# Kernel tuning notes

Hardware: AMD Instinct MI355X
Metric: run time of the kernel (lower is better)

The kernel has to match this reference:

```python
"""Hybrid decoder trunk: DEPTH layers, each a single sandwich-normalised mixer sub-layer with four parallel head groups.

Each layer computes
  h = RMSNorm_pre(x) @ W_in                 (one combined input projection, columns partitioned among all groups + SiLU gate path)
  A: sliding-window (128) grouped-query softmax attention with per-head sinks, NoPE, banded 128-blocks
  B: short gated conv  y = B * conv3(C * x_in)  (causal depthwise width-3)
  C: multi-head latent attention (low-rank q / kv compression, decoupled rotary key), causal, 128-query blocks
  D: stick-breaking attention (sigmoid breaks, log-space cumulative sums, strictly causal, NoPE), 128-query blocks
  y = concat_g RMSNorm_g(out_g) * silu(gate)
  x <- x + RMSNorm_post(y @ W_out)
Inputs: x (BATCH, SEQ, D_MODEL) float32, positions (BATCH, SEQ) int32, per-layer stacked weights.
Output: (BATCH, SEQ, D_MODEL).
"""
import jax, jax.numpy as jnp
from jax import lax
import numpy as np

D_MODEL = 1024
BATCH = 2
SEQ = 8192
DEPTH = 2

BLOCK = 128
NORM_EPS = 1e-6
SWA_WINDOW = 128
SWA_HEADS = 4
SWA_KV_HEADS = 2
SWA_HEAD_DIM = 64
CONV_WIDTH = 256
CONV_K = 3
MLA_HEADS = 4
MLA_Q_RANK = 256
MLA_KV_RANK = 128
MLA_NOPE_DIM = 64
MLA_ROPE_DIM = 32
MLA_V_DIM = 64
ROPE_THETA = 10000.0
SB_HEADS = 4
SB_HEAD_DIM = 64
GROUP_WIDTH = 256
N_GROUPS = 4
D_MIX = GROUP_WIDTH * N_GROUPS

A_Q = SWA_HEADS * SWA_HEAD_DIM
A_KV = SWA_KV_HEADS * SWA_HEAD_DIM
SB_W = SB_HEADS * SB_HEAD_DIM
IN_SIZES = (A_Q, A_KV, A_KV,
            CONV_WIDTH, CONV_WIDTH, CONV_WIDTH,
            MLA_Q_RANK, MLA_KV_RANK, MLA_ROPE_DIM,
            SB_W, SB_W, SB_W,
            D_MIX)
D_IN = int(sum(IN_SIZES))
SPLIT_IDX = [int(v) for v in np.cumsum(IN_SIZES)[:-1]]


def rmsnorm(x, g):
    x32 = x.astype(jnp.float32)
    y = x32 * lax.rsqrt(jnp.mean(x32 * x32, axis=-1, keepdims=True) + NORM_EPS)
    return (y * g.astype(jnp.float32)).astype(x.dtype)


def to_blocks(t):
    b, s = t.shape[:2]
    t = t.reshape((b, s // BLOCK, BLOCK) + t.shape[2:])
    return jnp.moveaxis(t, 1, 0)


def from_blocks(t):
    t = jnp.moveaxis(t, 0, 1)
    return t.reshape((t.shape[0], t.shape[1] * t.shape[2]) + t.shape[3:])


def rope(x, pos):
    half = x.shape[-1] // 2
    freqs = ROPE_THETA ** (-jnp.arange(half, dtype=jnp.float32) / half)
    ang = pos.astype(jnp.float32)[..., None] * freqs
    ang = ang.reshape(ang.shape[:2] + (1,) * (x.ndim - 3) + (half,))
    cos, sin = jnp.cos(ang), jnp.sin(ang)
    x32 = x.astype(jnp.float32)
    x1, x2 = x32[..., :half], x32[..., half:]
    return jnp.concatenate([x1 * cos - x2 * sin, x1 * sin + x2 * cos], axis=-1).astype(x.dtype)


def swa_sink_attention(q, k, v, sinks):
    b, s, h, d = q.shape
    kvh = k.shape[2]
    g = h // kvh
    nb = s // BLOCK
    qb = q.reshape(b, nb, BLOCK, kvh, g, d).astype(jnp.float32)
    kb = k.reshape(b, nb, BLOCK, kvh, d).astype(jnp.float32)
    vb = v.reshape(b, nb, BLOCK, kvh, d).astype(jnp.float32)
    prev = lambda t: jnp.concatenate([jnp.zeros_like(t[:, :1]), t[:, :-1]], axis=1)
    kk = jnp.concatenate([prev(kb), kb], axis=2)
    vv = jnp.concatenate([prev(vb), vb], axis=2)
    scores = jnp.einsum('bnqhgd,bnkhd->bnhgqk', qb, kk) * (d ** -0.5)
    qi = jnp.arange(BLOCK)[:, None]
    kj = jnp.arange(2 * BLOCK)[None, :]
    diff = qi + BLOCK - kj
    blk = jnp.arange(nb)[:, None, None]
    valid = (diff >= 0) & (diff < SWA_WINDOW) & (blk * BLOCK + kj - BLOCK >= 0)
    scores = jnp.where(valid[None, :, None, None], scores, -jnp.inf)
    sink = jnp.broadcast_to(sinks.astype(jnp.float32).reshape(1, 1, kvh, g, 1, 1), scores.shape[:-1] + (1,))
    probs = jax.nn.softmax(jnp.concatenate([scores, sink], axis=-1), axis=-1)[..., :-1]
    out = jnp.einsum('bnhgqk,bnkhd->bnqhgd', probs, vv)
    return out.reshape(b, s, h * d).astype(q.dtype)


def short_gated_conv(bg, cg, xin, conv_w, conv_b):
    u = cg * xin
    y = lax.conv_general_dilated(u, conv_w[:, None, :], window_strides=(1,),
                                 padding=[(CONV_K - 1, 0)],
                                 dimension_numbers=('NWC', 'WIO', 'NWC'),
                                 feature_group_count=u.shape[-1])
    return bg * (y + conv_b)


def causal_softmax_attention(q, k, v):
    b, s, h, dk = q.shape
    scale = dk ** -0.5
    kf = k.astype(jnp.float32)
    vf = v.astype(jnp.float32)
    kpos = jnp.arange(s)

    def step(args):
        qblk, i = args
        sc = jnp.einsum('bqhd,bkhd->bhqk', qblk.astype(jnp.float32), kf) * scale
        qpos = i * BLOCK + jnp.arange(BLOCK)
        sc = jnp.where(kpos[None, :] <= qpos[:, None], sc, -jnp.inf)
        p = jax.nn.softmax(sc, axis=-1)
        return jnp.einsum('bhqk,bkhd->bqhd', p, vf)

    out = lax.map(step, (to_blocks(q), jnp.arange(s // BLOCK)))
    return from_blocks(out).reshape(b, s, -1).astype(q.dtype)


def mla(cq, ckv, kr, pos, g_q, w_uq, g_kv, w_ukv):
    b, s, _ = cq.shape
    q = (rmsnorm(cq, g_q) @ w_uq).reshape(b, s, MLA_HEADS, MLA_NOPE_DIM + MLA_ROPE_DIM)
    q = jnp.concatenate([q[..., :MLA_NOPE_DIM], rope(q[..., MLA_NOPE_DIM:], pos)], axis=-1)
    kv = (rmsnorm(ckv, g_kv) @ w_ukv).reshape(b, s, MLA_HEADS, MLA_NOPE_DIM + MLA_V_DIM)
    k_nope, v = kv[..., :MLA_NOPE_DIM], kv[..., MLA_NOPE_DIM:]
    k_rope = jnp.broadcast_to(rope(kr, pos)[:, :, None, :], (b, s, MLA_HEADS, MLA_ROPE_DIM))
    k = jnp.concatenate([k_nope, k_rope], axis=-1)
    return causal_softmax_attention(q, k, v)


def stick_breaking_attention(q, k, v):
    b, s, h, d = q.shape
    scale = d ** -0.5
    kf = k.astype(jnp.float32)
    vf = v.astype(jnp.float32)
    kpos = jnp.arange(s)

    def step(args):
        qblk, i = args
        z = jnp.einsum('bqhd,bkhd->bhqk', qblk.astype(jnp.float32), kf) * scale
        qpos = i * BLOCK + jnp.arange(BLOCK)
        mask = kpos[None, :] < qpos[:, None]
        log_keep = jnp.where(mask, jax.nn.log_sigmoid(-z), 0.0)
        after = lax.cumsum(log_keep, axis=3, reverse=True) - log_keep
        a = jnp.where(mask, jnp.exp(jax.nn.log_sigmoid(z) + after), 0.0)
        return jnp.einsum('bhqk,bkhd->bqhd', a, vf)

    out = lax.map(step, (to_blocks(q), jnp.arange(s // BLOCK)))
    return from_blocks(out).reshape(b, s, -1).astype(q.dtype)


def hybrid_layer(x, pos, g_pre, w_in, sinks, conv_w, conv_b, g_cq, w_uq, g_ckv, w_ukv, g_grp, w_out, g_post):
    b, s, _ = x.shape
    h = rmsnorm(x, g_pre) @ w_in
    (a_q, a_k, a_v, b_b, b_c, b_x, c_q, c_kv, c_kr, d_q, d_k, d_v, gate) = jnp.split(h, SPLIT_IDX, axis=-1)
    ya = swa_sink_attention(a_q.reshape(b, s, SWA_HEADS, SWA_HEAD_DIM),
                            a_k.reshape(b, s, SWA_KV_HEADS, SWA_HEAD_DIM),
                            a_v.reshape(b, s, SWA_KV_HEADS, SWA_HEAD_DIM), sinks)
    yb = short_gated_conv(b_b, b_c, b_x, conv_w, conv_b)
    yc = mla(c_q, c_kv, c_kr, pos, g_cq, w_uq, g_ckv, w_ukv)
    yd = stick_breaking_attention(d_q.reshape(b, s, SB_HEADS, SB_HEAD_DIM),
                                  d_k.reshape(b, s, SB_HEADS, SB_HEAD_DIM),
                                  d_v.reshape(b, s, SB_HEADS, SB_HEAD_DIM))
    y = jnp.stack([ya, yb, yc, yd], axis=2)
    y = rmsnorm(y, g_grp.reshape(N_GROUPS, GROUP_WIDTH)).reshape(b, s, D_MIX)
    y = y * jax.nn.silu(gate)
    return x + rmsnorm(y @ w_out, g_post)


def setup_inputs(seed: int = 0) -> dict:
    key = jax.random.key(seed)
    ks = jax.random.split(key, 16)
    f32 = jnp.float32
    nrm = lambda k, shape, scale: jax.random.normal(k, shape, f32) * scale
    gain = lambda k, shape: 1.0 + 0.02 * jax.random.normal(k, shape, f32)
    x = jax.random.normal(ks[0], (BATCH, SEQ, D_MODEL), f32)
    positions = jnp.broadcast_to(jnp.arange(SEQ, dtype=jnp.int32)[None, :], (BATCH, SEQ))
    return {
        "x": x,
        "positions": positions,
        "norm_pre": gain(ks[1], (DEPTH, D_MODEL)),
        "w_in": nrm(ks[2], (DEPTH, D_MODEL, D_IN), D_MODEL ** -0.5),
        "attn_sinks": nrm(ks[3], (DEPTH, SWA_HEADS), 0.5),
        "conv_w": nrm(ks[4], (DEPTH, CONV_K, CONV_WIDTH), CONV_K ** -0.5),
        "conv_b": nrm(ks[5], (DEPTH, CONV_WIDTH), 0.01),
        "mla_q_norm": gain(ks[6], (DEPTH, MLA_Q_RANK)),
        "mla_w_uq": nrm(ks[7], (DEPTH, MLA_Q_RANK, MLA_HEADS * (MLA_NOPE_DIM + MLA_ROPE_DIM)), MLA_Q_RANK ** -0.5),
        "mla_kv_norm": gain(ks[8], (DEPTH, MLA_KV_RANK)),
        "mla_w_ukv": nrm(ks[9], (DEPTH, MLA_KV_RANK, MLA_HEADS * (MLA_NOPE_DIM + MLA_V_DIM)), MLA_KV_RANK ** -0.5),
        "group_norm": gain(ks[10], (DEPTH, D_MIX)),
        "w_out": nrm(ks[11], (DEPTH, D_MIX, D_MODEL), D_MIX ** -0.5),
        "norm_post": gain(ks[12], (DEPTH, D_MODEL)),
    }


def reference(x, positions, norm_pre, w_in, attn_sinks, conv_w, conv_b, mla_q_norm, mla_w_uq,
              mla_kv_norm, mla_w_ukv, group_norm, w_out, norm_post):
    for l in range(DEPTH):
        x = hybrid_layer(x, positions, norm_pre[l], w_in[l], attn_sinks[l], conv_w[l], conv_b[l],
                         mla_q_norm[l], mla_w_uq[l], mla_kv_norm[l], mla_w_ukv[l],
                         group_norm[l], w_out[l], norm_post[l])
    return x
```

## Files before the change

kernel.hip:

```cpp
#include <hip/hip_runtime.h>
#include <hip/hip_cooperative_groups.h>
#include <cstdio>
#include <cstdint>
#include <cmath>
namespace pg8 {
#define PG8_LAS __attribute__((address_space(3)))
typedef unsigned short bf16_t;
typedef short bf16x8 __attribute__((ext_vector_type(8)));
typedef float f32x4 __attribute__((ext_vector_type(4)));
typedef unsigned u32x4 __attribute__((ext_vector_type(4)));
constexpr int BM = 256, BK = 64, HALF = 128, HTB = HALF * BK * 2  , STAGE_BYTES = 8 * HTB, NXCD = 8, WGM = 8;

__host__ __device__ __forceinline__ int lds_byte(int r, int c) { const int st = (r >> 4) * 2 + (c >> 5), rr = r & 15, cc = c & 31, ob = rr * 64 + cc * 2; return st * 1024 + (ob ^ (((ob >> 9) & 1) << 5)); }
__host__ __device__ __forceinline__ void stage_rc(int b, int& R, int& C) { const int st = b / 1024, sb = b % 1024, swz = sb ^ (((sb >> 9) & 1) << 5); R = (st >> 1) * 16 + swz / 64; C = (st & 1) * 32 + (swz % 64) / 2; }
__host__ __device__ __forceinline__ int perm32(int rho) { const int n = rho >> 4, i = rho & 15; return 8 * (i >> 2) + 4 * n + (i & 3); }

struct Unit { int pm, pn; };
struct Gemm { const bf16_t* A; const bf16_t* Bt; int M, N, K; };

struct StaticOrder {
    int nM, nN, nwg, G, c;
    __host__ __device__ void init(int M, int N, int G_, int c_) { nM = M / BM; nN = N / BM; nwg = nM * nN; G = G_; c = c_; }
    __host__ __device__ bool next(int i, Unit& u) const {
        const long L = (long)i * G + c; if (L >= nwg) return false;
// ... 524 lines not shown
                p0 = MFMA32(k0, qf[s], p0); p1 = MFMA32(k1, qf[s], p1); }
            if (kt0 + 1 >= qb) {
                const int kb0 = 32 * kt0 + 8 * h;
#pragma unroll
                for (int i = 0; i < 16; ++i) { const int kv = kb0 + 16 * (i >> 3) + (i & 7); if (kv > q) p0[i] = -INFINITY; if (kv + 32 > q) p1[i] = -INFINITY; }
            }
            float ra_ = MX3(p0[0], p0[1], p1[0]), rb_ = MX3(p0[2], p0[3], p1[1]); ra_ = MX3(ra_, p1[2], p1[3]);
#pragma unroll
            for (int i = 4; i < 16; i += 4) { ra_ = MX3(ra_, p0[i], p0[i + 1]); rb_ = MX3(rb_, p0[i + 2], p0[i + 3]); ra_ = MX3(ra_, p1[i], p1[i + 1]); rb_ = MX3(rb_, p1[i + 2], p1[i + 3]); }
            const float rm = xh_max(fmaxf(ra_, rb_));
            if (first || __any(rm > 6.f)) {
                const float dl = first ? rm : fmaxf(rm, 0.f);
                m += dl;
#pragma unroll
                for (int i = 0; i < 16; ++i) { p0[i] -= dl; p1[i] -= dl; negm[i] = -m; }
                if (!first) { const float f = ex2(-dl); l *= f;
#pragma unroll
                    for (int i = 0; i < 16; ++i) { const float fi = __shfl(f, crow(i, h)); o0[i] *= fi; o1[i] *= fi; } }
                first = false;
            }
            float ls = 0.f;
#pragma unroll
            for (int i = 0; i < 16; ++i) { p0[i] = ex2(p0[i]); p1[i] = ex2(p1[i]); ls += p0[i] + p1[i]; }
            l += ls;
            float e[8];
#pragma unroll
            for (int ks = 0; ks < 4; ++ks) {
#pragma unroll
                for (int j = 0; j < 8; ++j) e[j] = (ks < 2) ? p0[8 * ks + j] : p1[8 * (ks - 2) + j];
                const bf16x8 pa = pack8(e);
                const bf16x8 v0 = *(const LAS bf16x8*)(tb + vfo + 32 * ks), v1 = *(const LAS bf16x8*)(tb + vfo + 32 * VP + 32 * ks);
                o0 = MFMA32(pa, v0, o0); o1 = MFMA32(pa, v1, o1);
            }
        }
        MLA_DMA_WAIT();
        __syncthreads();
    }
#undef MLA_DMA
#undef MLA_DMA_WAIT
    if (first) m = -1e30f;
    l = xh_sum(l);
    LAS float* mg = (LAS float*)(lds + MRG_OFF) + w4 * (34 * 64) + lane;
    if (kh == 1) {
#pragma unroll
        for (int i = 0; i < 16; ++i) { mg[i * 64] = o0[i]; mg[(16 + i) * 64] = o1[i]; }
        mg[32 * 64] = m; mg[33 * 64] = l;
    }
    __syncthreads();
    if (kh == 0) {
        const float mb = mg[32 * 64], lb = mg[33 * 64];
        const float mn = fmaxf(m, mb), fa = ex2(m - mn), fb = ex2(mb - mn), inv = 1.f / (l * fa + lb * fb), ga = fa * inv, gb = fb * inv;
        LAS bf16_t* stg = (LAS bf16_t*)(lds + wave * 4096);
        LAS bf16_t* sp = stg + (4 * h) * 64 + r;
#pragma unroll
        for (int i = 0; i < 16; ++i) { const float ra = __shfl(ga, crow(i, h)), rb = __shfl(gb, crow(i, h)); const int ro = ((i & 3) + 8 * (i >> 2)) * 64;
            sp[ro] = f2bf(o0[i] * ra + mg[i * 64] * rb); sp[ro + 32] = f2bf(o1[i] * ra + mg[(16 + i) * 64] * rb); }
        o_flush(stg, Y + ((size_t)b * SEQ + 32 * qb) * DM + 512 + hh * 64, DM, lane);
    }
    __syncthreads();
}

__device__ __forceinline__ void sb_unit(const bf16_t* __restrict__ Qrow0, int qpitch, const bf16_t* __restrict__ Kb, int kpitch, const bf16_t* __restrict__ VT,
                                        int qb, bf16_t* __restrict__ Orow0, int opitch, int lane, LAS bf16_t* stg) {
    const int r = lane & 31, h = lane >> 5;
    const int pr = (r & ~12) | ((r & 8) >> 1) | ((r & 4) << 1);
    bf16x8 qf[4];
#pragma unroll
    for (int s = 0; s < 4; ++s) qf[s] = *(const bf16x8*)(Qrow0 + (size_t)r * qpitch + 16 * s + 8 * h);
    f32x16 o0, o1;
#pragma unroll
    for (int i = 0; i < 16; ++i) { o0[i] = 0.f; o1[i] = 0.f; }
    float carry = 0.f;
    const int q = 32 * qb + r;
    const bf16_t* kp = Kb + (size_t)(32 * qb + pr) * kpitch + 8 * h;
    const bf16_t* vp = VT + (size_t)r * SEQ + 32 * qb + 8 * h;
    bf16x8 kf[4];
#pragma unroll
    for (int s = 0; s < 4; ++s) kf[s] = *(const bf16x8*)(kp + 16 * s);
    for (int kt = qb; kt >= 0; --kt) {
        bf16x8 kn[4];
        if (kt > 0) {
#pragma unroll
            for (int s = 0; s < 4; ++s) kn[s] = *(const bf16x8*)(kp - (size_t)32 * kpitch + 16 * s);
        } else {
#pragma unroll
            for (int s = 0; s < 4; ++s) kn[s] = kf[s];
        }
        const bf16x8 v00 = *(const bf16x8*)(vp), v01 = *(const bf16x8*)(vp + 32 * SEQ), v10 = *(const bf16x8*)(vp + 16), v11 = *(const bf16x8*)(vp + 32 * SEQ + 16);
        f32x16 p;
#pragma unroll
        for (int i = 0; i < 16; ++i) p[i] = 0.f;
#pragma unroll
        for (int s = 0; s < 4; ++s) p = MFMA32(kf[s], qf[s], p);
        const bool diag = (kt == qb);
        const int k0 = 32 * kt + 8 * h;
        float sfx[16];
#pragma unroll
        for (int i = 0; i < 16; ++i) {
            const float z = p[i];
            float L = -(fmaxf(z, 0.f) + lg2(1.f + ex2(-fabsf(z))));
            if (diag) { const int kv = k0 + 16 * (i >> 3) + (i & 7); if (!(kv < q)) L = 0.f; }
            sfx[i] = L;
        }
#pragma unroll
        for (int g = 0; g < 2; ++g)
#pragma unroll
            for (int j = 6; j >= 0; --j) sfx[8 * g + j] += sfx[8 * g + j + 1];
        const float T0 = sfx[0], T1 = sfx[8];
        const float TP0 = __shfl_xor(T0, 32), TP1 = __shfl_xor(T1, 32);
        const float off1 = (h ? 0.f : TP1) + carry, off0 = T1 + TP1 + (h ? 0.f : TP0) + carry;
        float e[16];
#pragma unroll
        for (int i = 0; i < 16; ++i) {
            float a = ex2(p[i] + sfx[i] + (i < 8 ? off0 : off1));
            if (diag) { const int kv = k0 + 16 * (i >> 3) + (i & 7); if (!(kv < q)) a = 0.f; }
            e[i] = a;
        }
        carry += (T0 + T1) + (TP0 + TP1);
        const bf16x8 pa0 = pack8(e), pa1 = pack8(e + 8);
        o0 = MFMA32(pa0, v00, o0); o1 = MFMA32(pa0, v01, o1);
        o0 = MFMA32(pa1, v10, o0); o1 = MFMA32(pa1, v11, o1);
        if (__all(carry < -150.f)) break;
#pragma unroll
        for (int s = 0; s < 4; ++s) kf[s] = kn[s];
        kp -= (size_t)32 * kpitch; vp -= 32;
    }
    LAS bf16_t* sp = stg + (4 * h) * 64 + r;
#pragma unroll
    for (int i = 0; i < 16; ++i) { const int ro = ((i & 3) + 8 * (i >> 2)) * 64; sp[ro] = f2bf(o0[i]); sp[ro + 32] = f2bf(o1[i]); }
    o_flush(stg, Orow0, opitch, lane);
}


constexpr int AKP = 144;
constexpr int SWA_NK = 384, SWA_VP = SWA_NK * 2 + 16, SWA_KB = SWA_NK * AKP;
constexpr int SB_NK = 448, SB_VP = SB_NK * 2 + 16, SB_KB = SB_NK * AKP;
constexpr int STG_OFF = 122880, MISC_OFF = STG_OFF + 8 * 4096;
static_assert(SWA_KB + 64 * SWA_VP <= STG_OFF && SB_KB + 64 * SB_VP <= STG_OFF && MISC_OFF + 1024 == LDS_BYTES, "window LDS map");
template <int NK, int VPB>
__device__ __forceinline__ void stage_kv64(const bf16_t* __restrict__ Kb, int kpitch, const bf16_t* __restrict__ VT, int key0, LAS unsigned char* lds, int tid) {
    constexpr int NCH = NK * 8 / 512, VC = NK / 8;
    u32x4 kr[NCH], vr[NCH];
#pragma unroll
    for (int i = 0; i < NCH; ++i) { const int c = tid + 512 * i, row = c >> 3, cc = c & 7; int key = key0 + row; key = key < 0 ? 0 : key;
        kr[i] = *(const u32x4*)(Kb + (size_t)key * kpitch + 8 * cc); }
#pragma unroll
    for (int i = 0; i < NCH; ++i) { const int c = tid + 512 * i, d = c / VC, cc = c - d * VC; int key = key0 + 8 * cc; key = key < 0 ? 0 : key;
        vr[i] = *(const u32x4*)(VT + (size_t)d * SEQ + key); }
#pragma unroll
    for (int i = 0; i < NCH; ++i) { const int c = tid + 512 * i, row = c >> 3, cc = c & 7; *(LAS u32x4*)(lds + row * AKP + 16 * cc) = kr[i]; }
#pragma unroll
    for (int i = 0; i < NCH; ++i) { const int c = tid + 512 * i, d = c / VC, cc = c - d * VC; *(LAS u32x4*)(lds + NK * AKP + d * VPB + 16 * cc) = vr[i]; }
}
__device__ __forceinline__ void swa_wave_lds(const bf16_t* __restrict__ Qrow0, int qpitch, const LAS unsigned char* lds, int qb, int kt_base, float sink2,
                                             bf16_t* __restrict__ Orow0, int opitch, int lane, LAS bf16_t* stg) {
    const int r = lane & 31, h = lane >> 5;
    const int pr = (r & ~12) | ((r & 8) >> 1) | ((r & 4) << 1);
    bf16x8 qf[4];
#pragma unroll
    for (int s = 0; s < 4; ++s) qf[s] = *(const bf16x8*)(Qrow0 + (size_t)r * qpitch + 16 * s + 8 * h);
    f32x16 o0, o1;
#pragma unroll
    for (int i = 0; i < 16; ++i) { o0[i] = 0.f; o1[i] = 0.f; }
    float m = -1e30f, l = 0.f;
    const int q = 32 * qb + r, kt_begin = qb - 4 > 0 ? qb - 4 : 0;
    for (int kt = kt_begin; kt <= qb; ++kt) {
        const int rel = kt - kt_base;
        const LAS unsigned char* kp = lds + (32 * rel + pr) * AKP + 16 * h;
        const LAS unsigned char* vp = lds + SWA_KB + r * SWA_VP + (32 * rel + 8 * h) * 2;
        f32x16 p;
#pragma unroll
        for (int i = 0; i < 16; ++i) p[i] = 0.f;
#pragma unroll
        for (int s = 0; s < 4; ++s) p = MFMA32(*(const LAS bf16x8*)(kp + 32 * s), qf[s], p);
        if (kt == qb || kt == qb - 4) {
            const int k0 = 32 * kt + 8 * h;
#pragma unroll
            for (int i = 0; i < 16; ++i) { const int kv = k0 + 16 * (i >> 3) + (i & 7); const bool ok = (kv <= q) && (kv > q - 128); if (!ok) p[i] = -INFINITY; }
        }
        float rm = MX3(p[0], p[1], p[2]);
#pragma unroll
        for (int i = 3; i < 15; i += 2) rm = MX3(rm, p[i], p[i + 1]);
        rm = xh_max(fmaxf(rm, p[15]));
        if (__any(rm > m + 6.f)) {
            const float mn = fmaxf(m, rm), f = ex2(m - mn); m = mn; l *= f;
#pragma unroll
            for (int i = 0; i < 16; ++i) { const float fi = __shfl(f, crow(i, h)); o0[i] *= fi; o1[i] *= fi; }
        }
        float e[16];
#pragma unroll
        for (int i = 0; i < 16; ++i) { e[i] = ex2(p[i] - m); l += e[i]; }
        const bf16x8 pa0 = pack8(e), pa1 = pack8(e + 8);
        o0 = MFMA32(pa0, *(const LAS bf16x8*)(vp), o0); o1 = MFMA32(pa0, *(const LAS bf16x8*)(vp + 32 * SWA_VP), o1);
        o0 = MFMA32(pa1, *(const LAS bf16x8*)(vp + 32), o0); o1 = MFMA32(pa1, *(const LAS bf16x8*)(vp + 32 * SWA_VP + 32), o1);
    }
    l = xh_sum(l);
    l += ex2(sink2 - m);
    const float inv = 1.f / l;
    LAS bf16_t* sp = stg + (4 * h) * 64 + r;
#pragma unroll
    for (int i = 0; i < 16; ++i) { const float fi = __shfl(inv, crow(i, h)); const int ro = ((i & 3) + 8 * (i >> 2)) * 64;
        sp[ro] = f2bf(o0[i] * fi); sp[ro + 32] = f2bf(o1[i] * fi); }
    o_flush(stg, Orow0, opitch, lane);
}
#define SB_STEP(KT_, V00_, V01_, V10_, V11_) do { \
        const bool diag = ((KT_) == qb); const int k0 = 32 * (KT_) + 8 * h; float sfx[16]; \
        _Pragma("unroll") for (int i = 0; i < 16; ++i) { const float z = p[i]; float L = -(fmaxf(z, 0.f) + lg2(1.f + ex2(-fabsf(z)))); \
            if (diag) { const int kv = k0 + 16 * (i >> 3) + (i & 7); if (!(kv < q)) L = 0.f; } sfx[i] = L; } \
        _Pragma("unroll") for (int g = 0; g < 2; ++g) _Pragma("unroll") for (int j = 6; j >= 0; --j) sfx[8 * g + j] += sfx[8 * g + j + 1]; \
        const float T0 = sfx[0], T1 = sfx[8]; const float TP0 = xh_other(T0, h), TP1 = xh_other(T1, h); \
        const float off1 = (h ? 0.f : TP1) + carry, off0 = T1 + TP1 + (h ? 0.f : TP0) + carry; float e[16]; \
        _Pragma("unroll") for (int i = 0; i < 16; ++i) { float a = ex2(p[i] + sfx[i] + (i < 8 ? off0 : off1)); \
            if (diag) { const int kv = k0 + 16 * (i >> 3) + (i & 7); if (!(kv < q)) a = 0.f; } e[i] = a; } \
        carry += (T0 + T1) + (TP0 + TP1); \
        const bf16x8 pa0 = pack8(e), pa1 = pack8(e + 8); \
        o0 = MFMA32(pa0, (V00_), o0); o1 = MFMA32(pa0, (V01_), o1); o0 = MFMA32(pa1, (V10_), o0); o1 = MFMA32(pa1, (V11_), o1); } while (0)
__device__ __forceinline__ void sb_wave_lds(const bf16_t* __restrict__ Qrow0, int qpitch, const LAS unsigned char* lds, const bf16_t* __restrict__ Kb, int kpitch,
                                            const bf16_t* __restrict__ VT, int qb, int kt_base, bf16_t* __restrict__ Orow0, int opitch, int lane, LAS bf16_t* stg) {
    const int r = lane & 31, h = lane >> 5;
    const int pr = (r & ~12) | ((r & 8) >> 1) | ((r & 4) << 1);
    bf16x8 qf[4];
#pragma unroll
    for (int s = 0; s < 4; ++s) qf[s] = *(const bf16x8*)(Qrow0 + (size_t)r * qpitch + 16 * s + 8 * h);
    f32x16 o0, o1;
#pragma unroll
    for (int i = 0; i < 16; ++i) { o0[i] = 0.f; o1[i] = 0.f; }
    float carry = 0.f;
    const int q = 32 * qb + r;
    const int kt_lo = kt_base > 0 ? kt_base : 0;
    bool done = false;
    int kt = qb;
    for (; kt >= kt_lo; --kt) {
        const int rel = kt - kt_base;
        const LAS unsigned char* kp = lds + (32 * rel + pr) * AKP + 16 * h;
        const LAS unsigned char* vp = lds + SB_KB + r * SB_VP + (32 * rel + 8 * h) * 2;
        f32x16 p;
#pragma unroll
        for (int i = 0; i < 16; ++i) p[i] = 0.f;
#pragma unroll
        for (int s = 0; s < 4; ++s) p = MFMA32(*(const LAS bf16x8*)(kp + 32 * s), qf[s], p);
        SB_STEP(kt, *(const LAS bf16x8*)(vp), *(const LAS bf16x8*)(vp + 32 * SB_VP), *(const LAS bf16x8*)(vp + 32), *(const LAS bf16x8*)(vp + 32 * SB_VP + 32));
        if (__all(carry < -150.f)) { done = true; break; }
    }
    if (!done && kt >= 0) {
        const bf16_t* kp = Kb + (size_t)(32 * kt + pr) * kpitch + 8 * h;
        const bf16_t* vp = VT + (size_t)r * SEQ + 32 * kt + 8 * h;
        for (; kt >= 0; --kt) {
            bf16x8 kf[4];
#pragma unroll
            for (int s = 0; s < 4; ++s) kf[s] = *(const bf16x8*)(kp + 16 * s);
            const bf16x8 v00 = *(const bf16x8*)(vp), v01 = *(const bf16x8*)(vp + 32 * SEQ), v10 = *(const bf16x8*)(vp + 16), v11 = *(const bf16x8*)(vp + 32 * SEQ + 16);
            f32x16 p;
#pragma unroll
            for (int i = 0; i < 16; ++i) p[i] = 0.f;
#pragma unroll
            for (int s = 0; s < 4; ++s) p = MFMA32(kf[s], qf[s], p);
            SB_STEP(kt, v00, v01, v10, v11);
            if (__all(carry < -150.f)) break;
            kp -= (size_t)32 * kpitch; vp -= 32;
        }
    }
    LAS bf16_t* sp = stg + (4 * h) * 64 + r;
#pragma unroll
    for (int i = 0; i < 16; ++i) { const int ro = ((i & 3) + 8 * (i >> 2)) * 64; sp[ro] = f2bf(o0[i]); sp[ro + 32] = f2bf(o1[i]); }
    o_flush(stg, Orow0, opitch, lane);
}
#undef SB_STEP

#define XB_TMO      128
#define XB_XCNT(j)  (256  + 64 * (j))
#define XB_XSUB(j)  (1280 + 64 * (j))
#define XB_XGEN(j)  (2304 + 64 * (j))
#define XB_TOP      3328
#define XB_TOPGEN   3392
#define XCD_BAR_WORDS 3456
#define XB_SPIN_CAP (1u << 18)

__device__ __forceinline__ unsigned xb_ld(unsigned* p)              { return __hip_atomic_load(p, __ATOMIC_RELAXED, __HIP_MEMORY_SCOPE_AGENT); }
__device__ __forceinline__ unsigned xb_add(unsigned* p, unsigned v) { return __hip_atomic_fetch_add(p, v, __ATOMIC_RELAXED, __HIP_MEMORY_SCOPE_AGENT); }
__device__ __forceinline__ unsigned xb_xcc_id() { return (unsigned)__builtin_amdgcn_s_getreg((3 << 11) | 20) & 0xFu; }
#define XB_SPIN(cond, bar) do { unsigned _sp = 0; while (cond) { __builtin_amdgcn_s_sleep(1); \
    if ((++_sp & 255u) == 0u) { if (xb_ld(&(bar)[XB_TMO])) break; if (_sp > XB_SPIN_CAP) { atomicAdd(&(bar)[XB_TMO], 1u); break; } } } } while (0)

struct XcdBarrier {
    unsigned* bar; unsigned x;
    volatile LAS unsigned* st;
};

__device__ __forceinline__ XcdBarrier xcd_barrier_post(unsigned* bar, volatile LAS unsigned* st) {
    XcdBarrier b; b.bar = bar; b.x = xb_xcc_id(); b.st = st;
    if (threadIdx.x == 0) (void)xb_add(&bar[XB_XCNT(b.x)], 1u);
    return b;
}
__device__ __forceinline__ void xcd_barrier_complete(unsigned* bar, unsigned x, unsigned& nloc, unsigned& nx) {
    const unsigned G = gridDim.x * gridDim.y * gridDim.z;
    unsigned sum, cnt, mine, sp = 0u;
    for (;;) {
        sum = 0u; cnt = 0u; mine = 0u;
#pragma unroll
        for (unsigned j = 0; j < 16; ++j) { const unsigned c = xb_ld(&bar[XB_XCNT(j)]); sum += c; cnt += (c > 0u) ? 1u : 0u; mine = (j == x) ? c : mine; }
        if (sum == G) break;
        __builtin_amdgcn_s_sleep(1);
        if ((++sp & 255u) == 0u) { if (xb_ld(&bar[XB_TMO])) break; if (sp > XB_SPIN_CAP) { atomicAdd(&bar[XB_TMO], 1u); break; } }
    }
    nloc = mine > 0u ? mine : 1u; nx = cnt > 0u ? cnt : 1u;
}

__device__ __forceinline__ void xcd_barrier(const XcdBarrier& b) {
    asm volatile("s_waitcnt vmcnt(0)" ::: "memory");
    __syncthreads();
    if (threadIdx.x == 0) {
        unsigned* bar = b.bar;
        __builtin_amdgcn_s_waitcnt(0);
        unsigned nloc = b.st[0], nx = b.st[1];
        if (nloc == 0u) { xcd_barrier_complete(bar, b.x, nloc, nx); b.st[0] = nloc; b.st[1] = nx; }
        const unsigned old = xb_add(&bar[XB_XSUB(b.x)], 1u);
        const unsigned gen = old / nloc;
        if (old + 1u == (gen + 1u) * nloc) {
            __builtin_amdgcn_fence(__ATOMIC_RELEASE, "agent");
            asm volatile("s_waitcnt vmcnt(0)" ::: "memory");
            const unsigned og = xb_add(&bar[XB_TOP], 1u);
            const unsigned tg = og / nx;
            if (og + 1u == (tg + 1u) * nx) xb_add(&bar[XB_TOPGEN], 1u);
            else XB_SPIN(xb_ld(&bar[XB_TOPGEN]) == tg, bar);
            __builtin_amdgcn_fence(__ATOMIC_ACQUIRE, "agent");
            xb_add(&bar[XB_XGEN(b.x)], 1u);
            asm volatile("s_waitcnt vmcnt(0)" ::: "memory");
        } else {
            XB_SPIN(xb_ld(&bar[XB_XGEN(b.x)]) == gen, bar);
            __builtin_amdgcn_fence(__ATOMIC_ACQUIRE, "agent");
            asm volatile("s_waitcnt vmcnt(0)" ::: "memory");
        }
    }
    __syncthreads();
}

__global__ void __launch_bounds__(NTHREADS, 2) fwd(Params P) {
    extern __shared__ __attribute__((aligned(16))) unsigned char lds_raw[];
    LAS unsigned char* lds = (LAS unsigned char*)lds_raw;
    constexpr int G = 256, NGW = G * NWAVES, gthreads = G * NTHREADS;
    const int bx = blockIdx.x;
#if MK_COOP
    cooperative_groups::grid_group grid = cooperative_groups::this_grid();
    volatile LAS unsigned* MISC = (volatile LAS unsigned*)(lds + MISC_OFF);
    if (threadIdx.x < 64) MISC[threadIdx.x] = 0u;
    __syncthreads();
    XcdBarrier bar = xcd_barrier_post((unsigned*)(P.ws + WS_CTL) + CW_BAR, MISC + 8);
#endif
    for (int ph = P.ph_lo; ph < P.ph_hi; ++ph) {
        const int nrep = ((ph >= 1 && ph <= 6 && ((ph - 1) == MK_REP_K || (MK_REP_K == 6 && ph == 3))) || (ph == 0 && MK_REP_K == 7)) ? MK_REP_N : 1;
        for (int rep = 0; rep < nrep; ++rep) {
        int tid_o = threadIdx.x; asm volatile("" : "+v"(tid_o));
        const int tid = tid_o, lane = tid & 63, wave = __builtin_amdgcn_readfirstlane(tid >> 6);
        const int gw = bx * NWAVES + wave, gtid = bx * NTHREADS + tid;
        LAS bf16_t* stg = (LAS bf16_t*)(lds + 122880 + wave * 4096);
        unsigned char* ws = P.ws; asm volatile("" : "+s"(ws));
        unsigned* ctl = (unsigned*)(ws + WS_CTL);
        bf16_t* XN = (bf16_t*)(ws + WS_XN); bf16_t* H = (bf16_t*)(ws + WS_H);
        bf16_t* QC = (bf16_t*)(ws + WS_QC); bf16_t* KC = (bf16_t*)(ws + WS_KC);
        bf16_t* VTC = (bf16_t*)(ws + WS_VTC); bf16_t* VTA = (bf16_t*)(ws + WS_VTA); bf16_t* VTD = (bf16_t*)(ws + WS_VTD);
        bf16_t* Y = (bf16_t*)(ws + WS_Y);
        if (ph == 0) {
            {
                LAS float* scr = (LAS float*)(lds + wave * 16384);
                constexpr int I_IN = (DM / 64) * (DIN / 32), I_OUT = (DM / 64) * (DM / 32), I_UQ = (256 / 64) * (384 / 32), I_UKV = (128 / 64) * (512 / 32), I_L = I_IN + I_OUT + I_UQ + I_UKV;
                for (int it = gw; it < NLAYER * I_L; it += NGW) {
                    const int l = it / I_L; int v = it - l * I_L;
                    if (v < I_IN) { wT_item(P.w_in + (size_t)l * DM * DIN, DM, DIN, P.norm_pre + l * DM, (bf16_t*)(ws + WS_WIN) + (size_t)l * DINP * DM, C_AQ, C_AQ + 256, C_DQ, C_DQ + 256, SC64, scr, v, lane); continue; } v -= I_IN;
                    if (v < I_OUT) { wT_item(P.w_out + (size_t)l * DM * DM, DM, DM, P.g_grp + l * DM, (bf16_t*)(ws + WS_WOUT) + (size_t)l * DM * DM, 0, 0, 0, 0, 1.f, scr, v, lane); continue; } v -= I_OUT;
                    if (v < I_UQ) { wT_item(P.w_uq + (size_t)l * 256 * 384, 256, 384, P.g_cq + l * 256, (bf16_t*)(ws + WS_WUQ + (size_t)l * 262144), 0, 0, 0, 0, 1.f, scr, v, lane); continue; } v -= I_UQ;
                    wT_item(P.w_ukv + (size_t)l * 128 * 512, 128, 512, P.g_ckv + l * 128, (bf16_t*)(ws + WS_WUKV + (size_t)l * 131072), 0, 0, 0, 0, 1.f, scr, v, lane);
                }
                for (int it = gtid; it < NLAYER * (DINP - DIN) * (DM / 8); it += gthreads) { const int l = it / ((DINP - DIN) * (DM / 8)), v = it - l * ((DINP - DIN) * (DM / 8));
                    *(u32x4*)((bf16_t*)(ws + WS_WIN) + (size_t)l * DINP * DM + (size_t)DIN * DM + (size_t)v * 8) = (u32x4){0u, 0u, 0u, 0u}; }
            }
            { const float* __restrict__ xr = P.x; bf16_t* __restrict__ xo = XN;
#pragma unroll 2
              for (int mrow = gw; mrow < M_TOK; mrow += NGW) rms_row_to_bf16(xr + (size_t)mrow * DM, xo + (size_t)mrow * DM, lane); }
        } else {
            const int l = (ph - 1) / 6, k = (ph - 1) % 6;
            if (k == 0 || k == 4) {
                if (k == 0) {
                    pg8::Gemm g{XN, (const bf16_t*)(ws + WS_WIN) + (size_t)l * DINP * DM, M_TOK, DINP, DM}; pg8::StaticOrder S; S.init(M_TOK, DINP, G, bx);
                    pg8::EpiBf16<0> E{H, DINP, nullptr, 0, 0, 1.f};
                    pg8::gemm_phase<pg8::EpiBf16<0>, pg8::StaticOrder, true, true>(lds, g, S, E);
                } else {
                    pg8::Gemm g{XN, (const bf16_t*)(ws + WS_WOUT) + (size_t)l * DM * DM, M_TOK, DM, DM}; pg8::StaticOrder S; S.init(M_TOK, DM, G, bx);
                    pg8::EpiBf16<0> E{Y, DM, nullptr, 0, 0, 1.f};
                    pg8::gemm_phase<pg8::EpiBf16<0>, pg8::StaticOrder, true, true>(lds, g, S, E);
                }
            } else if (k == 1) {
                const bf16_t* WUQ = (const bf16_t*)(ws + WS_WUQ + (size_t)l * 262144);
                const bf16_t* WUKV = (const bf16_t*)(ws + WS_WUKV + (size_t)l * 131072);
                {
                    const int hh = bx & 3, tg = bx >> 2;
                    u32x4 wq[6], wk[4];
#pragma unroll
                    for (int i = 0; i < 6; ++i) { const int c = tid + 512 * i, row = c >> 5, cc = c & 31; wq[i] = *(const u32x4*)(WUQ + (size_t)(hh * 96 + row) * 256 + 8 * cc); }
#pragma unroll
                    for (int i = 0; i < 4; ++i) { const int c = tid + 512 * i, row = c >> 4, cc = c & 15; wk[i] = *(const u32x4*)(WUKV + (size_t)(hh * 128 + row) * 128 + 8 * cc); }
#pragma unroll
                    for (int i = 0; i < 6; ++i) { const int c = tid + 512 * i, row = c >> 5, cc = c & 31; *(LAS u32x4*)(lds + row * WQP + 16 * cc) = wq[i]; }
#pragma unroll
                    for (int i = 0; i < 4; ++i) { const int c = tid + 512 * i, row = c >> 4, cc = c & 15; *(LAS u32x4*)(lds + WQ_BYTES + row * WKP + 16 * cc) = wk[i]; }
                    __syncthreads();
                    const int tb = 8 * tg + wave;
                    mq_unit(H, lds, P.pos, QC, tb, hh, lane);
                    mkv_unit(H, lds + WQ_BYTES, P.pos, KC, VTC, tb, hh, lane, stg);
                }
                constexpr int NTB = M_TOK / 32;
                constexpr int U_VTA = NTB * 2, U_VTD = NTB * 4, U_CONV = M_TOK / 8;
                constexpr int U_ALL = U_VTA + U_VTD + U_CONV;
                for (int u = gw; u < U_ALL; u += NGW) {
                    int v = u;
                    if (v < U_VTA) { vt_unit(H, C_AV, 2, VTA, v >> 1, v & 1, lane, stg); continue; } v -= U_VTA;
                    if (v < U_VTD) { vt_unit(H, C_DV, 4, VTD, v >> 2, v & 3, lane, stg); continue; } v -= U_VTD;
                    conv_unit(H, P.conv_w + l * 768, P.conv_b + l * 256, Y, v, lane);
                }
            } else if (k == 2) {
                if (rep == 0 || MK_REP_K == 2)
                for (int pu = bx; pu < 256; pu += G) {
                    const int bh = pu & 7, Gq = pu >> 3;
                    mla_unit_blk(QC, KC, VTC, Y, bh, 63 - Gq, lds, tid);
                    mla_unit_blk(QC, KC, VTC, Y, bh, Gq, lds, tid);
                }
                if (rep == 0 || MK_REP_K == 6) {
                    const int bh = bx & 7, G8 = bx >> 3, b = bh >> 2, hh = bh & 3, qb = 8 * G8 + wave;
                    const size_t row0 = (size_t)b * SEQ + 32 * qb;
                    LAS bf16_t* ostg = (LAS bf16_t*)(lds + STG_OFF + wave * 4096);
                    {
                        const int kvh = hh >> 1;
                        const bf16_t* Kb = H + (size_t)b * SEQ * DINP + C_AK + kvh * 64;
                        const bf16_t* VT = VTA + (size_t)(b * 2 + kvh) * 64 * SEQ;
                        stage_kv64<SWA_NK, SWA_VP>(Kb, DINP, VT, 256 * G8 - 128, lds, tid);
                        __syncthreads();
                        swa_wave_lds(H + row0 * DINP + C_AQ + hh * 64, DINP, lds, qb, 8 * G8 - 4, P.sinks[l * 4 + hh] * LOG2E, Y + row0 * DM + hh * 64, DM, lane, ostg);
                        __syncthreads();
                    }
                    {
                        const bf16_t* Kb = H + (size_t)b * SEQ * DINP + C_DK + hh * 64;
                        const bf16_t* VT = VTD + (size_t)(b * 4 + hh) * 64 * SEQ;
                        stage_kv64<SB_NK, SB_VP>(Kb, DINP, VT, 256 * G8 - 192, lds, tid);
                        __syncthreads();
                        sb_wave_lds(H + row0 * DINP + C_DQ + hh * 64, DINP, lds, Kb, DINP, VT, qb, 8 * G8 - 6, Y + row0 * DM + 768 + hh * 64, DM, lane, ostg);
                        __syncthreads();
                    }
                }
            } else if (k == 3) {
                const bf16_t* __restrict__ Yr = Y; const bf16_t* __restrict__ Hr = H; bf16_t* __restrict__ XNw = XN;
#pragma unroll 2
                for (int mrow = gw; mrow < M_TOK; mrow += NGW) {
                    const u32x4* yp = (const u32x4*)(Yr + (size_t)mrow * DM) + 2 * lane;
                    const u32x4* gp = (const u32x4*)(Hr + (size_t)mrow * DINP + C_GATE) + 2 * lane;
                    const u32x4 y0 = yp[0], y1 = yp[1], g0 = gp[0], g1 = gp[1];
                    float yv[16], gv[16];
#pragma unroll
                    for (int j = 0; j < 4; ++j) { yv[2 * j] = bflo(y0[j]); yv[2 * j + 1] = bfhi(y0[j]); yv[8 + 2 * j] = bflo(y1[j]); yv[8 + 2 * j + 1] = bfhi(y1[j]);
                                                  gv[2 * j] = bflo(g0[j]); gv[2 * j + 1] = bfhi(g0[j]); gv[8 + 2 * j] = bflo(g1[j]); gv[8 + 2 * j + 1] = bfhi(g1[j]); }
                    float ss = 0.f;
#pragma unroll
                    for (int j = 0; j < 16; ++j) ss += yv[j] * yv[j];
                    ss += __shfl_xor(ss, 1); ss += __shfl_xor(ss, 2); ss += __shfl_xor(ss, 4); ss += __shfl_xor(ss, 8);
                    const float rs = rsqrtf(ss * (1.f / 256.f) + EPS);
                    float o[16];
#pragma unroll
                    for (int j = 0; j < 16; ++j) { const float gg = gv[j]; o[j] = yv[j] * rs * gg * __builtin_amdgcn_rcpf(1.f + ex2(-gg * LOG2E)); }
                    u32x4 w0, w1;
#pragma unroll
                    for (int j = 0; j < 4; ++j) { w0[j] = pk2(o[2 * j], o[2 * j + 1]); w1[j] = pk2(o[8 + 2 * j], o[8 + 2 * j + 1]); }
                    u32x4* op = (u32x4*)(XNw + (size_t)mrow * DM) + 2 * lane;
                    op[0] = w0; op[1] = w1;
                }
            } else {
                const float* base = P.x;
                const float* gpost = P.g_post + l * DM;
                for (int mrow0 = gw; mrow0 < M_TOK; mrow0 += 2 * NGW) {
                    f32x4 zz[2][4], xv[2][4]; float s1[2] = {0.f, 0.f}, s2[2] = {0.f, 0.f};
                    const bool two = (mrow0 + NGW < M_TOK);
#pragma unroll
                    for (int rr = 0; rr < 2; ++rr) { const int mrow = (rr == 0 || two) ? mrow0 + rr * NGW : mrow0;
#pragma unroll
                        for (int j = 0; j < 4; ++j) { const u32x2 w = ((const u32x2*)(Y + (size_t)mrow * DM))[lane + 64 * j]; zz[rr][j] = (f32x4){bflo(w.x), bfhi(w.x), bflo(w.y), bfhi(w.y)};
                            if (l == 0) xv[rr][j] = ((const f32x4*)(base + (size_t)mrow * DM))[lane + 64 * j];
                            else { const u32x2 xb = ((const u32x2*)(P.out + (size_t)mrow * DM))[lane + 64 * j]; xv[rr][j] = (f32x4){bflo(xb.x), bfhi(xb.x), bflo(xb.y), bfhi(xb.y)}; } } }
                    f32x4 gpv[4];
#pragma unroll
                    for (int j = 0; j < 4; ++j) gpv[j] = ((const f32x4*)gpost)[lane + 64 * j];
#pragma unroll
                    for (int rr = 0; rr < 2; ++rr)
#pragma unroll
                        for (int j = 0; j < 4; ++j) s1[rr] += (zz[rr][j].x * zz[rr][j].x + zz[rr][j].y * zz[rr][j].y) + (zz[rr][j].z * zz[rr][j].z + zz[rr][j].w * zz[rr][j].w);
                    const float rz0 = rsqrtf(wave_sum(s1[0]) * (1.f / DM) + EPS), rz1 = rsqrtf(wave_sum(s1[1]) * (1.f / DM) + EPS);
#pragma unroll
                    for (int rr = 0; rr < 2; ++rr) { const float rz = rr ? rz1 : rz0;
#pragma unroll
                        for (int j = 0; j < 4; ++j) { xv[rr][j] = xv[rr][j] + zz[rr][j] * rz * gpv[j];
                            s2[rr] += (xv[rr][j].x * xv[rr][j].x + xv[rr][j].y * xv[rr][j].y) + (xv[rr][j].z * xv[rr][j].z + xv[rr][j].w * xv[rr][j].w); } }
#pragma unroll
                    for (int rr = 0; rr < 2; ++rr) { if (rr == 1 && !two) break; const int mrow = mrow0 + rr * NGW;
#pragma unroll
                        for (int j = 0; j < 4; ++j) {
                            if (l + 1 < NLAYER) { u32x2 o; o.x = pk2(xv[rr][j].x, xv[rr][j].y); o.y = pk2(xv[rr][j].z, xv[rr][j].w); ((u32x2*)(P.out + (size_t)mrow * DM))[lane + 64 * j] = o; }
                            else ((f32x4*)(P.out + (size_t)mrow * DM))[lane + 64 * j] = xv[rr][j]; } }
                    if (l + 1 < NLAYER) {
                        const float r0 = rsqrtf(wave_sum(s2[0]) * (1.f / DM) + EPS), r1 = rsqrtf(wave_sum(s2[1]) * (1.f / DM) + EPS);
#pragma unroll
                        for (int rr = 0; rr < 2; ++rr) { if (rr == 1 && !two) break; const int mrow = mrow0 + rr * NGW; const float rs = rr ? r1 : r0;
#pragma unroll
                            for (int j = 0; j < 4; ++j) { u32x2 o; o.x = pk2(xv[rr][j].x * rs, xv[rr][j].y * rs); o.y = pk2(xv[rr][j].z * rs, xv[rr][j].w * rs); ((u32x2*)(XN + (size_t)mrow * DM))[lane + 64 * j] = o; } }
                    }
                }
            }
            }
        }
        if (ph + 1 < P.ph_hi) {
#if MK_COOP
            if (P.ph_hi < 0) grid.sync();
            xcd_barrier(bar);
#endif
        }
    }
}
}

extern "C" void kernel_launch(void* const* d_in, const int* in_sizes, int n_in, void* d_out, int out_size, void* d_ws, size_t ws_size, hipStream_t stream) {
    using namespace mk;
    static int grid = 0;
    if (grid == 0) {
        if (n_in != 14 || out_size != M_TOK * DM || ws_size < WS_END) { fprintf(stderr, "kernel_launch: unexpected shapes (n_in %d out %d ws %zu)\n", n_in, out_size, ws_size); grid = -1; return; }
        int dev = 0, cus = 0, per_cu = 0;
        (void)hipGetDevice(&dev); (void)hipDeviceGetAttribute(&cus, hipDeviceAttributeMultiprocessorCount, dev);
        if (hipFuncSetAttribute((const void*)fwd, hipFuncAttributeMaxDynamicSharedMemorySize, LDS_BYTES) != hipSuccess) { fprintf(stderr, "kernel_launch: hipFuncSetAttribute failed\n"); grid = -1; return; }
        if (hipOccupancyMaxActiveBlocksPerMultiprocessor(&per_cu, (const void*)fwd, NTHREADS, LDS_BYTES) != hipSuccess || per_cu < 1) { fprintf(stderr, "kernel_launch: occupancy query says %d\n", per_cu); per_cu = 1; }
        (void)hipGetLastError();
        if (cus < 256) { fprintf(stderr, "kernel_launch: built for a 256-CU device (one workgroup per CU), found %d CUs\n", cus); grid = -1; return; }
        grid = 256;
    }
    if (grid < 0) return;
    (void)hipMemsetAsync((char*)d_ws + WS_CTL, 0, CTL_BYTES, stream);
    Params p{};
    p.x = (const float*)d_in[0]; p.pos = (const int*)d_in[1]; p.norm_pre = (const float*)d_in[2]; p.w_in = (const float*)d_in[3]; p.sinks = (const float*)d_in[4];
    p.conv_w = (const float*)d_in[5]; p.conv_b = (const float*)d_in[6]; p.g_cq = (const float*)d_in[7]; p.w_uq = (const float*)d_in[8]; p.g_ckv = (const float*)d_in[9];
    p.w_ukv = (const float*)d_in[10]; p.g_grp = (const float*)d_in[11]; p.w_out = (const float*)d_in[12]; p.g_post = (const float*)d_in[13];
    p.out = (float*)d_out; p.ws = (unsigned char*)d_ws;
    constexpr int NPH = 1 + 6 * NLAYER;
#if MK_COOP
    p.ph_lo = 0; p.ph_hi = NPH;
    void* args[] = {&p};
    hipError_t e = hipLaunchCooperativeKernel((const void*)fwd, dim3(grid), dim3(NTHREADS), args, LDS_BYTES, stream);
    if (e != hipSuccess) fprintf(stderr, "kernel_launch: cooperative launch failed: %s (grid %d)\n", hipGetErrorString(e), grid);
#else
    for (int ph = 0; ph < NPH; ++ph) { p.ph_lo = ph; p.ph_hi = ph + 1; hipLaunchKernelGGL(fwd, dim3(grid), dim3(NTHREADS), LDS_BYTES, stream, p); }
#endif
}
```

Before: 867.9 us.

## Drop V-transpose pre-pass; transpose V on the fly while staging into LDS

```diff
diff --git a/kernel.hip b/kernel.hip
--- a/kernel.hip
+++ b/kernel.hip
@@ -700,6 +700,27 @@
 #pragma unroll
     for (int i = 0; i < NCH; ++i) { const int c = tid + 512 * i, d = c / VC, cc = c - d * VC; *(LAS u32x4*)(lds + NK * AKP + d * VPB + 16 * cc) = vr[i]; }
 }
+template <int NK, int VPB>
+__device__ __forceinline__ void stage_kv64_T(const bf16_t* __restrict__ Kb, int kpitch, const bf16_t* __restrict__ Vb, int vpitch, int key0, LAS unsigned char* lds, int tid) {
+    constexpr int NCH = NK * 8 / 512, NB = NK / 32;
+    const int lane = tid & 63, wave = __builtin_amdgcn_readfirstlane(tid >> 6), r = lane & 31, h = lane >> 5;
+    u32x4 kr[NCH]; bf16x8 vv[2][4];
+#pragma unroll
+    for (int i = 0; i < NCH; ++i) { const int c = tid + 512 * i, row = c >> 3, cc = c & 7; int key = key0 + row; key = key < 0 ? 0 : key;
+        kr[i] = *(const u32x4*)(Kb + (size_t)key * kpitch + 8 * cc); }
+#pragma unroll
+    for (int t = 0; t < 2; ++t) { const int tbk = wave + 8 * t; if (tbk < NB) { int key = key0 + 32 * tbk + r; key = key < 0 ? 0 : key;
+#pragma unroll
+        for (int c = 0; c < 4; ++c) vv[t][c] = *(const bf16x8*)(Vb + (size_t)key * vpitch + 32 * h + 8 * c); } }
+#pragma unroll
+    for (int i = 0; i < NCH; ++i) { const int c = tid + 512 * i, row = c >> 3, cc = c & 7; *(LAS u32x4*)(lds + row * AKP + 16 * cc) = kr[i]; }
+#pragma unroll
+    for (int t = 0; t < 2; ++t) { const int tbk = wave + 8 * t; if (tbk < NB) { LAS bf16_t* sp = (LAS bf16_t*)(lds + NK * AKP + (32 * h) * VPB) + 32 * tbk + r;
+#pragma unroll
+        for (int c = 0; c < 4; ++c)
+#pragma unroll
+            for (int j = 0; j < 8; ++j) sp[(8 * c + j) * (VPB / 2)] = (bf16_t)vv[t][c][j]; } }
+}
 __device__ __forceinline__ void swa_wave_lds(const bf16_t* __restrict__ Qrow0, int qpitch, const LAS unsigned char* lds, int qb, int kt_base, float sink2,
                                              bf16_t* __restrict__ Orow0, int opitch, int lane, LAS bf16_t* stg) {
     const int r = lane & 31, h = lane >> 5;
@@ -764,7 +785,7 @@
         const bf16x8 pa0 = pack8(e), pa1 = pack8(e + 8); \
         o0 = MFMA32(pa0, (V00_), o0); o1 = MFMA32(pa0, (V01_), o1); o0 = MFMA32(pa1, (V10_), o0); o1 = MFMA32(pa1, (V11_), o1); } while (0)
 __device__ __forceinline__ void sb_wave_lds(const bf16_t* __restrict__ Qrow0, int qpitch, const LAS unsigned char* lds, const bf16_t* __restrict__ Kb, int kpitch,
-                                            const bf16_t* __restrict__ VT, int qb, int kt_base, bf16_t* __restrict__ Orow0, int opitch, int lane, LAS bf16_t* stg) {
+                                            const bf16_t* __restrict__ Vb, int vpitch, int qb, int kt_base, bf16_t* __restrict__ Orow0, int opitch, int lane, LAS bf16_t* stg) {
     const int r = lane & 31, h = lane >> 5;
     const int pr = (r & ~12) | ((r & 8) >> 1) | ((r & 4) << 1);
     bf16x8 qf[4];
@@ -792,12 +813,14 @@
     }
     if (!done && kt >= 0) {
         const bf16_t* kp = Kb + (size_t)(32 * kt + pr) * kpitch + 8 * h;
-        const bf16_t* vp = VT + (size_t)r * SEQ + 32 * kt + 8 * h;
         for (; kt >= 0; --kt) {
             bf16x8 kf[4];
 #pragma unroll
             for (int s = 0; s < 4; ++s) kf[s] = *(const bf16x8*)(kp + 16 * s);
-            const bf16x8 v00 = *(const bf16x8*)(vp), v01 = *(const bf16x8*)(vp + 32 * SEQ), v10 = *(const bf16x8*)(vp + 16), v11 = *(const bf16x8*)(vp + 32 * SEQ + 16);
+            bf16x8 v00, v01, v10, v11;
+            { const bf16_t* vg = Vb + (size_t)(32 * kt + 8 * h) * vpitch + r;
+#pragma unroll
+              for (int j = 0; j < 8; ++j) { v00[j] = (short)vg[(size_t)j * vpitch]; v01[j] = (short)vg[(size_t)j * vpitch + 32]; v10[j] = (short)vg[(size_t)(16 + j) * vpitch]; v11[j] = (short)vg[(size_t)(16 + j) * vpitch + 32]; } }
             f32x16 p;
 #pragma unroll
             for (int i = 0; i < 16; ++i) p[i] = 0.f;
@@ -805,7 +828,7 @@
             for (int s = 0; s < 4; ++s) p = MFMA32(kf[s], qf[s], p);
             SB_STEP(kt, v00, v01, v10, v11);
             if (__all(carry < -150.f)) break;
-            kp -= (size_t)32 * kpitch; vp -= 32;
+            kp -= (size_t)32 * kpitch;
         }
     }
     LAS bf16_t* sp = stg + (4 * h) * 64 + r;
@@ -957,12 +980,9 @@
                     mkv_unit(H, lds + WQ_BYTES, P.pos, KC, VTC, tb, hh, lane, stg);
                 }
                 constexpr int NTB = M_TOK / 32;
-                constexpr int U_VTA = NTB * 2, U_VTD = NTB * 4, U_CONV = M_TOK / 8;
-                constexpr int U_ALL = U_VTA + U_VTD + U_CONV;
+                constexpr int U_ALL = M_TOK / 8;
                 for (int u = gw; u < U_ALL; u += NGW) {
-                    int v = u;
-                    if (v < U_VTA) { vt_unit(H, C_AV, 2, VTA, v >> 1, v & 1, lane, stg); continue; } v -= U_VTA;
-                    if (v < U_VTD) { vt_unit(H, C_DV, 4, VTD, v >> 2, v & 3, lane, stg); continue; } v -= U_VTD;
+                    const int v = u;
                     conv_unit(H, P.conv_w + l * 768, P.conv_b + l * 256, Y, v, lane);
                 }
             } else if (k == 2) {
@@ -979,18 +999,17 @@
                     {
                         const int kvh = hh >> 1;
                         const bf16_t* Kb = H + (size_t)b * SEQ * DINP + C_AK + kvh * 64;
-                        const bf16_t* VT = VTA + (size_t)(b * 2 + kvh) * 64 * SEQ;
-                        stage_kv64<SWA_NK, SWA_VP>(Kb, DINP, VT, 256 * G8 - 128, lds, tid);
+                        stage_kv64_T<SWA_NK, SWA_VP>(Kb, DINP, H + (size_t)b * SEQ * DINP + C_AV + kvh * 64, DINP, 256 * G8 - 128, lds, tid);
                         __syncthreads();
                         swa_wave_lds(H + row0 * DINP + C_AQ + hh * 64, DINP, lds, qb, 8 * G8 - 4, P.sinks[l * 4 + hh] * LOG2E, Y + row0 * DM + hh * 64, DM, lane, ostg);
                         __syncthreads();
                     }
                     {
                         const bf16_t* Kb = H + (size_t)b * SEQ * DINP + C_DK + hh * 64;
-                        const bf16_t* VT = VTD + (size_t)(b * 4 + hh) * 64 * SEQ;
-                        stage_kv64<SB_NK, SB_VP>(Kb, DINP, VT, 256 * G8 - 192, lds, tid);
+                        const bf16_t* Vb = H + (size_t)b * SEQ * DINP + C_DV + hh * 64;
+                        stage_kv64_T<SB_NK, SB_VP>(Kb, DINP, Vb, DINP, 256 * G8 - 192, lds, tid);
                         __syncthreads();
-                        sb_wave_lds(H + row0 * DINP + C_DQ + hh * 64, DINP, lds, Kb, DINP, VT, qb, 8 * G8 - 6, Y + row0 * DM + 768 + hh * 64, DM, lane, ostg);
+                        sb_wave_lds(H + row0 * DINP + C_DQ + hh * 64, DINP, lds, Kb, DINP, Vb, DINP, qb, 8 * G8 - 6, Y + row0 * DM + 768 + hh * 64, DM, lane, ostg);
                         __syncthreads();
                     }
                 }
```

Result: no change. 859.1 us (-1.0%).
